# Kernel tuning notes

Measured on AMD Instinct MI355X. Metric: run time of the kernel, lower is better.

Reference implementation:

```python
"""One inference step of a 2-layer interleaved hybrid decoder (GLA / gated short-conv), post-LN DeepNorm.

Layer i uses mixer (i mod 2): layer 0 = gated linear attention (GLA, chunked, per-token causal),
layer 1 = gated short convolution (y = W_out(B * conv3(C * h))). Each layer is followed by a dense
squared-ReLU MLP. Every sub-layer is merged as x <- LayerNorm(ALPHA * x + f(x)).

Inputs:
  x_prompt  (BATCH, SEQ, D_MODEL)          new sequences, positions 0..SEQ-1
  x_sample  (DEC_BATCH, DEC_SEQ, D_MODEL)  new tokens at positions PAST_LEN..PAST_LEN+DEC_SEQ-1
  state_gla (N_GLA, DEC_BATCH, GLA_HEADS, GLA_DK_HEAD, GLA_DV_HEAD)  GLA recurrent matrix state
  state_conv (N_CONV, DEC_BATCH, CONV_WIDTH-1, D_MODEL)             last 2 conv input rows
  weights (see setup_inputs)
Returns the tuple:
  y_prompt             (BATCH, SEQ, D_MODEL)
  y_sample             (DEC_BATCH, DEC_SEQ, D_MODEL)
  new_state_gla_prompt (N_GLA, BATCH, GLA_HEADS, GLA_DK_HEAD, GLA_DV_HEAD)
  new_state_gla_sample (N_GLA, DEC_BATCH, GLA_HEADS, GLA_DK_HEAD, GLA_DV_HEAD)
  new_state_conv_prompt (N_CONV, BATCH, CONV_WIDTH-1, D_MODEL)
  new_state_conv_sample (N_CONV, DEC_BATCH, CONV_WIDTH-1, D_MODEL)
"""
import jax, jax.numpy as jnp
from jax import lax

D_MODEL = 1024
BATCH = 8
SEQ = 2048
DEPTH = 2
DEC_BATCH = 128
DEC_SEQ = 4

N_MIXERS = 2
GLA_HEADS = 4
GLA_DK = D_MODEL // 2
GLA_DV = D_MODEL
GLA_DK_HEAD = GLA_DK // GLA_HEADS
GLA_DV_HEAD = GLA_DV // GLA_HEADS
GLA_GATE_RANK = 16
GLA_TAU = 16.0
GLA_CHUNK = 64
GLA_IN = 2 * GLA_DK + 2 * GLA_DV + GLA_GATE_RANK
CONV_WIDTH = 3
D_FF = 4 * D_MODEL
N_GLA = (DEPTH + 1) // 2
N_CONV = DEPTH // 2
ALPHA = (2 * DEPTH) ** 0.25
BETA = (8 * DEPTH) ** -0.25
LN_EPS = 1e-5
RMS_EPS = 1e-6


def layer_norm(x, g, b):
    xf = x.astype(jnp.float32)
    mu = jnp.mean(xf, axis=-1, keepdims=True)
    var = jnp.mean(jnp.square(xf - mu), axis=-1, keepdims=True)
    return ((xf - mu) * lax.rsqrt(var + LN_EPS) * g.astype(jnp.float32) + b.astype(jnp.float32)).astype(x.dtype)


def gla_core(q, k, v, g, s0):
    """q,k,g: (B,T,H,dk) f32 (g = log forget gate); v: (B,T,H,dv) f32; s0: (B,H,dk,dv) f32.
    S_t = diag(exp(g_t)) S_{t-1} + k_t^T v_t ;  o_t = q_t S_t  (chunks only block the exact recurrence)."""
    bsz, t, nh, dk = q.shape
    dv = v.shape[-1]
    c = GLA_CHUNK if t % GLA_CHUNK == 0 else t
    n = t // c

    def blk(a):
        return a.reshape(bsz, n, c, nh, a.shape[-1]).transpose(0, 3, 1, 2, 4)

    q, k, v, g = blk(q), blk(k), blk(v), blk(g)
    b = jnp.cumsum(g, axis=3)
    b_last = b[..., -1:, :]
    q_dec = q * jnp.exp(b)
    k_dec = k * jnp.exp(-b)
    causal = jnp.tril(jnp.ones((c, c), dtype=bool))
    scores = jnp.where(causal, jnp.einsum('bhnid,bhnjd->bhnij', q_dec, k_dec), 0.0)
    o_intra = jnp.einsum('bhnij,bhnjv->bhniv', scores, v)
    kv = jnp.einsum('bhncd,bhncv->nbhdv', k * jnp.exp(b_last - b), v)
    decay = jnp.exp(b_last[..., 0, :]).transpose(2, 0, 1, 3)

    def step(s, inp):
        dec, kv_n = inp
        return dec[..., None] * s + kv_n, s

    s_final, s_prev = lax.scan(step, s0, (decay, kv))
    o_inter = jnp.einsum('bhncd,nbhdv->bhncv', q_dec, s_prev)
    o = (o_intra + o_inter).transpose(0, 2, 3, 1, 4).reshape(bsz, t, nh, dv)
    return o, s_final


def gla_mixer(x, s0, w_in, w_gate_up, b_gate, norm_g, w_o):
    bsz, t, _ = x.shape
    proj = x @ w_in
    q, k, v, r, gl = jnp.split(proj, [GLA_DK, 2 * GLA_DK, 2 * GLA_DK + GLA_DV, 2 * GLA_DK + 2 * GLA_DV], axis=-1)
    log_a = jax.nn.log_sigmoid((gl @ w_gate_up + b_gate).astype(jnp.float32)) / GLA_TAU
    q = q.astype(jnp.float32).reshape(bsz, t, GLA_HEADS, GLA_DK_HEAD) * (GLA_DK_HEAD ** -0.5)
    k = k.astype(jnp.float32).reshape(bsz, t, GLA_HEADS, GLA_DK_HEAD)
    v = v.astype(jnp.float32).reshape(bsz, t, GLA_HEADS, GLA_DV_HEAD)
    g = log_a.reshape(bsz, t, GLA_HEADS, GLA_DK_HEAD)
    o, s = gla_core(q, k, v, g, s0.astype(jnp.float32))
    o = o * lax.rsqrt(jnp.mean(jnp.square(o), axis=-1, keepdims=True) + RMS_EPS) * norm_g.astype(jnp.float32)
    o = o.reshape(bsz, t, GLA_DV).astype(x.dtype) * jax.nn.silu(r)
    return o @ w_o, s.astype(s0.dtype)


def conv_mixer(x, buf, w_in, w_conv, w_out):
    t = x.shape[1]
    bg, cg, h = jnp.split(x @ w_in, 3, axis=-1)
    u = cg * h
    full = jnp.concatenate([buf.astype(u.dtype), u], axis=1)
    conv = full[:, 0:t, :] * w_conv[0]
    for i in range(1, CONV_WIDTH):
        conv = conv + full[:, i:i + t, :] * w_conv[i]
    return (bg * conv) @ w_out, full[:, -(CONV_WIDTH - 1):, :].astype(buf.dtype)


def mlp(x, w_up, w_down):
    return jnp.square(jax.nn.relu(x @ w_up)) @ w_down


def trunk(x, gla_states, conv_bufs, gla_w_in, gla_w_gate_up, gla_b_gate, gla_norm_g, gla_w_o,
          conv_w_in, conv_w_conv, conv_w_out, mlp_w_up, mlp_w_down, ln1_g, ln1_b, ln2_g, ln2_b):
    new_gla, new_conv = [], []
    for i in range(DEPTH):
        j = i // N_MIXERS
        if i % N_MIXERS == 0:
            h, s = gla_mixer(x, gla_states[j], gla_w_in[j], gla_w_gate_up[j], gla_b_gate[j], gla_norm_g[j], gla_w_o[j])
            new_gla.append(s)
        else:
            h, s = conv_mixer(x, conv_bufs[j], conv_w_in[j], conv_w_conv[j], conv_w_out[j])
            new_conv.append(s)
        x = layer_norm(ALPHA * x + h, ln1_g[i], ln1_b[i])
        x = layer_norm(ALPHA * x + mlp(x, mlp_w_up[i], mlp_w_down[i]), ln2_g[i], ln2_b[i])
    return x, jnp.stack(new_gla), jnp.stack(new_conv)


def setup_inputs(seed: int = 0) -> dict:
    key = jax.random.key(seed)
    ks = jax.random.split(key, 20)
    nrm = jax.random.normal
    f32 = jnp.float32
    return {
        "x_prompt": nrm(ks[0], (BATCH, SEQ, D_MODEL), f32),
        "x_sample": nrm(ks[1], (DEC_BATCH, DEC_SEQ, D_MODEL), f32),
        "state_gla": 0.5 * nrm(ks[2], (N_GLA, DEC_BATCH, GLA_HEADS, GLA_DK_HEAD, GLA_DV_HEAD), f32),
        "state_conv": nrm(ks[3], (N_CONV, DEC_BATCH, CONV_WIDTH - 1, D_MODEL), f32),
        "gla_w_in": nrm(ks[4], (N_GLA, D_MODEL, GLA_IN), f32) * D_MODEL ** -0.5,
        "gla_w_gate_up": nrm(ks[5], (N_GLA, GLA_GATE_RANK, GLA_DK), f32) * GLA_GATE_RANK ** -0.5,
        "gla_b_gate": 0.1 * nrm(ks[6], (N_GLA, GLA_DK), f32),
        "gla_norm_g": 1.0 + 0.01 * nrm(ks[7], (N_GLA, GLA_HEADS, GLA_DV_HEAD), f32),
        "gla_w_o": nrm(ks[8], (N_GLA, GLA_DV, D_MODEL), f32) * (GLA_DV ** -0.5 * BETA),
        "conv_w_in": nrm(ks[9], (N_CONV, D_MODEL, 3 * D_MODEL), f32) * D_MODEL ** -0.5,
        "conv_w_conv": nrm(ks[10], (N_CONV, CONV_WIDTH, D_MODEL), f32) * CONV_WIDTH ** -0.5,
        "conv_w_out": nrm(ks[11], (N_CONV, D_MODEL, D_MODEL), f32) * (D_MODEL ** -0.5 * BETA),
        "mlp_w_up": nrm(ks[12], (DEPTH, D_MODEL, D_FF), f32) * D_MODEL ** -0.5,
        "mlp_w_down": nrm(ks[13], (DEPTH, D_FF, D_MODEL), f32) * (D_FF ** -0.5 * BETA),
        "ln1_g": 1.0 + 0.01 * nrm(ks[14], (DEPTH, D_MODEL), f32),
        "ln1_b": 0.01 * nrm(ks[15], (DEPTH, D_MODEL), f32),
        "ln2_g": 1.0 + 0.01 * nrm(ks[16], (DEPTH, D_MODEL), f32),
        "ln2_b": 0.01 * nrm(ks[17], (DEPTH, D_MODEL), f32),
    }


def reference(x_prompt, x_sample, state_gla, state_conv, gla_w_in, gla_w_gate_up, gla_b_gate, gla_norm_g,
              gla_w_o, conv_w_in, conv_w_conv, conv_w_out, mlp_w_up, mlp_w_down, ln1_g, ln1_b, ln2_g, ln2_b):
    weights = (gla_w_in, gla_w_gate_up, gla_b_gate, gla_norm_g, gla_w_o, conv_w_in, conv_w_conv, conv_w_out,
               mlp_w_up, mlp_w_down, ln1_g, ln1_b, ln2_g, ln2_b)
    gla0 = jnp.zeros((N_GLA, BATCH, GLA_HEADS, GLA_DK_HEAD, GLA_DV_HEAD), state_gla.dtype)
    conv0 = jnp.zeros((N_CONV, BATCH, CONV_WIDTH - 1, D_MODEL), state_conv.dtype)
    y_prompt, gla_p, conv_p = trunk(x_prompt, gla0, conv0, *weights)
    y_sample, gla_s, conv_s = trunk(x_sample, state_gla, state_conv, *weights)
    return (y_prompt, y_sample, gla_p, gla_s, conv_p, conv_s)
```

## Files before the change

kernel.hip:

```cpp
#include <hip/hip_runtime.h>
#include <hip/hip_cooperative_groups.h>
#include <cstdio>
#include <cstdint>
namespace cg = cooperative_groups;
namespace pg8 {
#define PG8_LAS __attribute__((address_space(3)))
typedef unsigned short bf16_t;
typedef short bf16x8 __attribute__((ext_vector_type(8)));
typedef float f32x4 __attribute__((ext_vector_type(4)));
typedef unsigned u32x4 __attribute__((ext_vector_type(4)));
constexpr int BM = 256, BK = 64, HALF = 128, HTB = HALF * BK * 2  , STAGE_BYTES = 8 * HTB, NXCD = 8, WGM = 8;

__host__ __device__ __forceinline__ int lds_byte(int r, int c) { const int st = (r >> 4) * 2 + (c >> 5), rr = r & 15, cc = c & 31, ob = rr * 64 + cc * 2; return st * 1024 + (ob ^ (((ob >> 9) & 1) << 5)); }
__host__ __device__ __forceinline__ void stage_rc(int b, int& R, int& C) { const int st = b / 1024, sb = b % 1024, swz = sb ^ (((sb >> 9) & 1) << 5); R = (st >> 1) * 16 + swz / 64; C = (st & 1) * 32 + (swz % 64) / 2; }
__host__ __device__ __forceinline__ int perm32(int rho) { const int n = rho >> 4, i = rho & 15; return 8 * (i >> 2) + 4 * n + (i & 3); }

struct Unit { int pm, pn; };
struct Gemm { const bf16_t* A; const bf16_t* Bt; int M, N, K; };

struct StaticOrder {
    int nM, nN, nwg, G, c;
    __host__ __device__ void init(int M, int N, int G_, int c_) { nM = M / BM; nN = N / BM; nwg = nM * nN; G = G_; c = c_; }
    __host__ __device__ bool next(int i, Unit& u) const {
        const long L = (long)i * G + c; if (L >= nwg) return false;
// ... 66 lines not shown
                            for (int e = 0; e < 4; ++e) { v0[e] = v0[e] * 0.08838834764831845f * __expf(b0[e]); v1[e] = v1[e] * 0.08838834764831845f * __expf(b1[e]); }
                            w.x = cvt_pk_bf16(v0[0], v0[1]); w.y = cvt_pk_bf16(v0[2], v0[3]); w.z = cvt_pk_bf16(v1[0], v1[1]); w.w = cvt_pk_bf16(v1[2], v1[3]);
                            *(u32x4*)(QD + (size_t)row * 512 + cl) = w;
                        } else {
                            const f32x4 l0 = *(const f32x4*)(Bc + (size_t)lrow * 512 + cl), l1 = *(const f32x4*)(Bc + (size_t)lrow * 512 + cl + 4);
                            f32x4 s0, s1;
#pragma unroll
                            for (int e = 0; e < 4; ++e) { s0[e] = v0[e] * __expf(l0[e] - b0[e]); s1[e] = v1[e] * __expf(l1[e] - b1[e]); v0[e] = v0[e] * __expf(-b0[e]); v1[e] = v1[e] * __expf(-b1[e]); }
                            w.x = cvt_pk_bf16(v0[0], v0[1]); w.y = cvt_pk_bf16(v0[2], v0[3]); w.z = cvt_pk_bf16(v1[0], v1[1]); w.w = cvt_pk_bf16(v1[2], v1[3]);
                            *(u32x4*)(KD + (size_t)row * 512 + cl) = w;
                            w.x = cvt_pk_bf16(s0[0], s0[1]); w.y = cvt_pk_bf16(s0[2], s0[3]); w.z = cvt_pk_bf16(s1[0], s1[1]); w.w = cvt_pk_bf16(s1[2], s1[3]);
                            *(u32x4*)(KS + (size_t)row * 512 + cl) = w;
                        }
                    } else {
                        const int cl = ((pn - 4) & 3) * 256 + bj * HALF + cw;
                        if (pn >= 8) {
#pragma unroll
                            for (int e = 0; e < 4; ++e) { v0[e] = v0[e] / (1.f + __expf(-v0[e])); v1[e] = v1[e] / (1.f + __expf(-v1[e])); } }
                        w.x = cvt_pk_bf16(v0[0], v0[1]); w.y = cvt_pk_bf16(v0[2], v0[3]); w.z = cvt_pk_bf16(v1[0], v1[1]); w.w = cvt_pk_bf16(v1[2], v1[3]);
                        if (pn >= 8) *(u32x4*)(RS + (size_t)row * 1024 + cl) = w; else *(u32x4*)(V + (size_t)row * 1024 + cl) = w;
                    } } }
    }
};
template <class Epi, class Sched, bool ALIGN_EPI = false, bool SP2 = false>
__device__ __forceinline__ void gemm_phase(PG8_LAS unsigned char* lds, const Gemm g, const Sched& S, const Epi& E) {
    const int tid = threadIdx.x, wid = __builtin_amdgcn_readfirstlane(tid >> 6), lane = tid & 63, wr = wid >> 2, wc = wid & 3, fr = lane & 15, fq = lane >> 4;
    const int K = g.K, nt = K / BK;
    unsigned voffA[2], voffB[2];
#pragma unroll
    for (int i = 0; i < 2; ++i) { int R, C; stage_rc(tid * 16 + i * 8192, R, C); const int Rb = Epi::PERM ? ((R & ~31) + perm32(R & 31)) : R;
        voffA[i] = (unsigned)(R * K + C) * 2u; voffB[i] = (unsigned)(Rb * K + C) * 2u; }
    const size_t kstep = (size_t)(BK * 2);
    const size_t hstep = (size_t)HALF * K * 2;
    const size_t tstep = 2 * hstep;
    const unsigned ldsw = (unsigned)wid * 1024u;
    const int aoff = lds_byte(wr * 64 + fr, fq * 8), boff = lds_byte(wc * 32 + fr, fq * 8);
#define PG8_SA(b, h) (((b) * 2 + (h)) * HTB)
#define PG8_SB(b, h) ((4 + (b) * 2 + (h)) * HTB)
#define PG8_STAGE(bufoff, gbase, voff) do { _Pragma("unroll") for (int _i = 0; _i < 2; ++_i) \
        __builtin_amdgcn_global_load_lds((const unsigned*)((const char*)(gbase) + (voff)[_i]), (PG8_LAS unsigned*)(lds + (bufoff) + ldsw + _i * 8192), 16, 0, 0); } while (0)
#define PG8_LDA(dst, b, h) do { _Pragma("unroll") for (int m = 0; m < 4; ++m) _Pragma("unroll") for (int k = 0; k < 2; ++k) dst[m][k] = *(const PG8_LAS bf16x8*)(lds + PG8_SA(b, h) + aoff + m * 2048 + k * 1024); } while (0)
#define PG8_LDB(dst, b, h) do { _Pragma("unroll") for (int n = 0; n < 2; ++n) _Pragma("unroll") for (int k = 0; k < 2; ++k) dst[n][k] = *(const PG8_LAS bf16x8*)(lds + PG8_SB(b, h) + boff + n * 2048 + k * 1024); } while (0)
#define PG8_MMA(ai, bj, At, Bt) do { __builtin_amdgcn_s_setprio(1); _Pragma("unroll") for (int m = 0; m < 4; ++m) _Pragma("unroll") for (int n = 0; n < 2; ++n) _Pragma("unroll") for (int k = 0; k < 2; ++k) \
        acc[ai][bj][m][n] = __builtin_amdgcn_mfma_f32_16x16x32_bf16(Bt[n][k], At[m][k], acc[ai][bj][m][n], 0, 0, 0); __builtin_amdgcn_s_setprio(0); } while (0)
#define PG8_WAIT_V(n) asm volatile("s_waitcnt vmcnt(" #n ")" ::: "memory")
#define PG8_WAIT_L(n) asm volatile("s_waitcnt lgkmcnt(" #n ")" ::: "memory")
#define PG8_BAR __builtin_amdgcn_s_barrier()
#define PG8_SCHED __builtin_amdgcn_sched_barrier(0)
    Unit cur, nxt; int ui = 0;
    if (!S.next(0, cur)) return;
    f32x4 acc[2][2][4][2];
#pragma unroll
    for (int a = 0; a < 2; ++a)
#pragma unroll
        for (int b = 0; b < 2; ++b)
#pragma unroll
            for (int m = 0; m < 4; ++m)
#pragma unroll
                for (int n = 0; n < 2; ++n) acc[a][b][m][n] = (f32x4){0.f, 0.f, 0.f, 0.f};
    bf16x8 At[4][2], B0[2][2], B1[2][2];
    const char* cA = (const char*)g.A + (size_t)cur.pm * tstep; const char* cB = (const char*)g.Bt + (size_t)cur.pn * tstep;
    S.a_ready(cur);
    if constexpr (SP2) {
        PG8_STAGE(PG8_SB(0, 0), cB, voffB); PG8_STAGE(PG8_SB(0, 1), cB + hstep, voffB); PG8_STAGE(PG8_SA(0, 0), cA, voffA); PG8_STAGE(PG8_SA(0, 1), cA + hstep, voffA);
        if (wr == 1) PG8_BAR;
        PG8_WAIT_V(2); PG8_BAR;
        PG8_STAGE(PG8_SB(1, 0), cB + kstep, voffB); PG8_STAGE(PG8_SA(1, 0), cA + kstep, voffA); PG8_STAGE(PG8_SB(1, 1), cB + hstep + kstep, voffB);
        PG8_WAIT_V(6); PG8_BAR;
    } else {
        PG8_STAGE(PG8_SB(0, 0), cB, voffB); PG8_STAGE(PG8_SA(0, 0), cA, voffA); PG8_STAGE(PG8_SB(0, 1), cB + hstep, voffB); PG8_STAGE(PG8_SA(0, 1), cA + hstep, voffA);
        if (wr == 1) PG8_BAR;
        PG8_WAIT_V(4); PG8_BAR;
        PG8_STAGE(PG8_SB(1, 0), cB + kstep, voffB); PG8_STAGE(PG8_SA(1, 0), cA + kstep, voffA); PG8_STAGE(PG8_SB(1, 1), cB + hstep + kstep, voffB);
        PG8_WAIT_V(6); PG8_BAR;
    }
    for (;;) {
        const bool has_next = S.next(ui + 1, nxt);
        const char* nA = has_next ? (const char*)g.A + (size_t)nxt.pm * tstep : cA; const char* nB = has_next ? (const char*)g.Bt + (size_t)nxt.pn * tstep : cB;
        for (int t = 0; t < nt; t += 2) {
            const bool last = (t == nt - 2);
            const char* a1 = cA + (size_t)(t + 1) * kstep;
            const char* a2 = last ? nA : cA + (size_t)(t + 2) * kstep; const char* b2 = last ? nB : cB + (size_t)(t + 2) * kstep;
            const char* a3 = a2 + kstep; const char* b3 = b2 + kstep;
            if (last && has_next) S.a_ready(nxt);
            if constexpr (SP2) {
            PG8_LDB(B0, 0, 0); PG8_LDB(B1, 0, 1); PG8_SCHED; PG8_LDA(At, 0, 0); PG8_STAGE(PG8_SA(1, 1), a1 + hstep, voffA);
            PG8_WAIT_V(8); PG8_WAIT_L(0); PG8_BAR; PG8_MMA(0, 0, At, B0); PG8_MMA(0, 1, At, B1); PG8_BAR; PG8_SCHED;
            PG8_LDA(At, 0, 1); PG8_STAGE(PG8_SB(0, 0), b2, voffB); PG8_STAGE(PG8_SB(0, 1), b2 + hstep, voffB); PG8_STAGE(PG8_SA(0, 0), a2, voffA);
            PG8_WAIT_V(8); PG8_WAIT_L(0); PG8_BAR; PG8_MMA(1, 0, At, B0); PG8_MMA(1, 1, At, B1); PG8_BAR; PG8_SCHED;
            PG8_LDB(B0, 1, 0); PG8_LDB(B1, 1, 1); PG8_SCHED; PG8_LDA(At, 1, 0); PG8_STAGE(PG8_SA(0, 1), a2 + hstep, voffA);
            PG8_WAIT_V(8); PG8_WAIT_L(0); PG8_BAR; PG8_MMA(0, 0, At, B0); PG8_MMA(0, 1, At, B1); PG8_BAR; PG8_SCHED;
            PG8_LDA(At, 1, 1); PG8_STAGE(PG8_SB(1, 0), b3, voffB); PG8_STAGE(PG8_SB(1, 1), b3 + hstep, voffB); PG8_STAGE(PG8_SA(1, 0), a3, voffA);
            PG8_WAIT_V(8); PG8_WAIT_L(0); PG8_BAR; PG8_MMA(1, 0, At, B0); PG8_MMA(1, 1, At, B1); PG8_BAR; PG8_SCHED;
            } else {
            PG8_LDB(B0, 0, 0); PG8_SCHED; PG8_LDA(At, 0, 0); PG8_STAGE(PG8_SA(1, 1), a1 + hstep, voffA);
            PG8_WAIT_L(8); PG8_BAR; PG8_WAIT_L(0); PG8_MMA(0, 0, At, B0); PG8_BAR; PG8_SCHED;
            PG8_LDB(B1, 0, 1); PG8_STAGE(PG8_SB(0, 0), b2, voffB);
            PG8_BAR; PG8_WAIT_L(0); PG8_MMA(0, 1, At, B1); PG8_BAR;
            PG8_LDA(At, 0, 1); PG8_STAGE(PG8_SA(0, 0), a2, voffA);
            PG8_BAR; PG8_WAIT_L(0); PG8_MMA(1, 0, At, B0); PG8_BAR; PG8_SCHED;
            PG8_STAGE(PG8_SB(0, 1), b2 + hstep, voffB);
            PG8_WAIT_V(6); PG8_BAR; PG8_MMA(1, 1, At, B1); PG8_BAR;
            PG8_LDB(B0, 1, 0); PG8_SCHED; PG8_LDA(At, 1, 0); PG8_STAGE(PG8_SA(0, 1), a2 + hstep, voffA);
            PG8_WAIT_L(8); PG8_BAR; PG8_WAIT_L(0); PG8_MMA(0, 0, At, B0); PG8_BAR; PG8_SCHED;
            PG8_LDB(B1, 1, 1); PG8_STAGE(PG8_SB(1, 0), b3, voffB);
            PG8_BAR; PG8_WAIT_L(0); PG8_MMA(0, 1, At, B1); PG8_BAR;
            PG8_LDA(At, 1, 1); PG8_STAGE(PG8_SA(1, 0), a3, voffA);
            PG8_BAR; PG8_WAIT_L(0); PG8_MMA(1, 0, At, B0); PG8_BAR; PG8_SCHED;
            PG8_STAGE(PG8_SB(1, 1), b3 + hstep, voffB);
            PG8_WAIT_V(6); PG8_BAR; PG8_MMA(1, 1, At, B1); PG8_BAR;
            }
        }
        if constexpr (ALIGN_EPI) { if (wr == 0) PG8_BAR; }
        if constexpr (!Epi::AFTER_DRAIN) { E(acc, cur, wr, wc, fr, fq); S.done(cur); }
        if (!has_next) break;
#pragma unroll
        for (int a = 0; a < 2; ++a)
#pragma unroll
            for (int b = 0; b < 2; ++b)
#pragma unroll
                for (int m = 0; m < 4; ++m)
#pragma unroll
                    for (int n = 0; n < 2; ++n) acc[a][b][m][n] = (f32x4){0.f, 0.f, 0.f, 0.f};
        cur = nxt; cA = nA; cB = nB; ++ui;
        if constexpr (ALIGN_EPI) { if (wr == 1) PG8_BAR; }
    }
    PG8_WAIT_V(0);
    if constexpr (!ALIGN_EPI) { if (wr == 0) PG8_BAR; }
    PG8_BAR;
    if constexpr (Epi::AFTER_DRAIN) { E.fused(acc, cur, wr, wc, fr, fq, lds, wid, lane); S.done(cur); }
#undef PG8_SA
#undef PG8_SB
#undef PG8_STAGE
#undef PG8_LDA
#undef PG8_LDB
#undef PG8_MMA
#undef PG8_WAIT_V
#undef PG8_WAIT_L
#undef PG8_BAR
#undef PG8_SCHED
}
}
#define LAS __attribute__((address_space(3)))
typedef unsigned short bf16;
typedef float f32x4 __attribute__((ext_vector_type(4)));
typedef short bf16x8 __attribute__((ext_vector_type(8)));
typedef unsigned v4u __attribute__((ext_vector_type(4)));
typedef unsigned v2u __attribute__((ext_vector_type(2)));

constexpr int NWAVES = 8, NT = NWAVES * 64;
constexpr int D = 1024, NP = 16384, NS = 512, M = NP + NS, FF = 4096, SEQ = 2048;
constexpr int GIN = 3088;
constexpr float ALPHA = 1.4142135623730951f, LN_EPS = 1e-5f, RMS_EPS = 1e-6f;
constexpr int LDS_BYTES = 147456;
constexpr size_t O_Y = 0, O_GLAP = 17301504, O_GLAS = 18350080, O_CONVP = 35127296, O_CONVS = 35143680;
constexpr size_t MiB = 1u << 20;
constexpr size_t WS_WGIN = 1 * MiB, WS_WCIN = 7 * MiB, WS_WO = 13 * MiB, WS_WOUT = 15 * MiB, WS_WUP0 = 17 * MiB, WS_WUP1 = 25 * MiB, WS_WDN0 = 33 * MiB, WS_WDN1 = 41 * MiB;
constexpr size_t WS_R0 = 49 * MiB;
constexpr size_t WS_R1 = 82 * MiB;
constexpr size_t WS_QD = 115 * MiB, WS_KD = WS_QD + (size_t)M * 512 * 2, WS_KS = WS_KD + (size_t)M * 512 * 2, WS_V = WS_KS + (size_t)M * 512 * 2, WS_RS = WS_V + (size_t)M * 1024 * 2;
constexpr size_t WS_H = 115 * MiB;
static_assert(WS_RS + (size_t)M * 1024 * 2 <= 256 * MiB && WS_H + (size_t)M * FF * 2 <= 256 * MiB, "ws map");

__device__ __forceinline__ float bf2f(unsigned h) { return __uint_as_float(h << 16); }
__device__ __forceinline__ unsigned f2bf(float f) { unsigned u = __builtin_bit_cast(unsigned, f); return (u + 0x7fffu + ((u >> 16) & 1u)) >> 16; }
__device__ __forceinline__ unsigned pk2(float lo, float hi) { return f2bf(lo) | (f2bf(hi) << 16); }
__device__ __forceinline__ float wave_sum(float v) {
#pragma unroll
    for (int o = 1; o < 64; o <<= 1) v += __shfl_xor(v, o);
    return v;
}
#define LDS_WAIT() asm volatile("s_waitcnt lgkmcnt(0)" ::: "memory")

__device__ __forceinline__ void transpose_item(const float* W, int K, int N, int ld, bf16* WT, LAS float* scr, int item, int lane) {
    const int nblk = N / 32, kb = item / nblk, nb = item % nblk, k0 = 64 * kb, n0 = 32 * nb;
#pragma unroll 8
    for (int i = 0; i < 32; ++i) { const int kk = 2 * i + (lane >> 5); scr[kk * 33 + (lane & 31)] = W[(size_t)(k0 + kk) * ld + n0 + (lane & 31)]; }
    LDS_WAIT(); asm volatile("" ::: "memory");
    const int c = lane & 7;
#pragma unroll
    for (int j = 0; j < 4; ++j) { const int n = (lane >> 3) + 8 * j; const LAS float* s = scr + (8 * c) * 33 + n;
        v4u o; o.x = pk2(s[0 * 33], s[1 * 33]); o.y = pk2(s[2 * 33], s[3 * 33]); o.z = pk2(s[4 * 33], s[5 * 33]); o.w = pk2(s[6 * 33], s[7 * 33]);
        *(v4u*)(WT + (size_t)(n0 + n) * K + k0 + 8 * c) = o; }
    LDS_WAIT(); asm volatile("" ::: "memory");
}

template <bool OUT_F32>
__device__ __forceinline__ void ln_row(const float* zrow, const float* g, const float* bta, void* orow, int lane) {
    const f32x4* xr = (const f32x4*)zrow + lane;
    f32x4 v[4]; float s = 0.f;
#pragma unroll
    for (int j = 0; j < 4; ++j) { v[j] = xr[64 * j]; s += (v[j].x + v[j].y) + (v[j].z + v[j].w); }
    const float mean = wave_sum(s) * (1.f / D); float s2 = 0.f;
#pragma unroll
    for (int j = 0; j < 4; ++j) { v[j] = v[j] - mean; s2 += (v[j].x * v[j].x + v[j].y * v[j].y) + (v[j].z * v[j].z + v[j].w * v[j].w); }
    const float rstd = 1.f / sqrtf(wave_sum(s2) * (1.f / D) + LN_EPS);
#pragma unroll
    for (int j = 0; j < 4; ++j) { const f32x4 gg = ((const f32x4*)g)[lane + 64 * j], bb = ((const f32x4*)bta)[lane + 64 * j]; const f32x4 o = v[j] * rstd * gg + bb;
        if (OUT_F32) ((f32x4*)orow)[lane + 64 * j] = o;
        else { v2u w; w.x = pk2(o.x, o.y); w.y = pk2(o.z, o.w); ((v2u*)orow)[lane + 64 * j] = w; } }
}
__device__ __forceinline__ float logsig(float x) { return fminf(x, 0.f) - log1pf(expf(-fabsf(x))); }

__device__ __forceinline__ void gate_item(LAS unsigned char* lds, int item, const float* xp, const float* xs, const float* w_in, const float* w_up, const float* b_gate, float* Bc, int tid) {
    LAS float* Wgl = (LAS float*)lds;
    LAS float* gl = (LAS float*)(lds + 65536);
    const int R0 = item * 64; const bool samp = R0 >= NP;
    const float* xbase = samp ? xs + (size_t)(R0 - NP) * D : xp + (size_t)R0 * D;
    for (int e = tid; e < 1024 * 16; e += NT) Wgl[e] = w_in[(size_t)(e >> 4) * GIN + 3072 + (e & 15)];
    __syncthreads();
    {
        const int r = tid >> 3, t8 = tid & 7;
        f32x4 a0 = {0.f, 0.f, 0.f, 0.f}, a1 = a0, a2 = a0, a3 = a0;
        const float* xr = xbase + (size_t)r * D;
#pragma unroll 4
        for (int it = 0; it < 32; ++it) { const int k4 = (it * 8 + t8) * 4; const f32x4 xv = *(const f32x4*)(xr + k4);
#pragma unroll
            for (int kk = 0; kk < 4; ++kk) { const LAS f32x4* wr_ = (const LAS f32x4*)(Wgl + (k4 + kk) * 16); const float xe = xv[kk];
                a0 += wr_[0] * xe; a1 += wr_[1] * xe; a2 += wr_[2] * xe; a3 += wr_[3] * xe; } }
#pragma unroll
        for (int o = 1; o < 8; o <<= 1) {
#pragma unroll
            for (int e = 0; e < 4; ++e) { a0[e] += __shfl_xor(a0[e], o); a1[e] += __shfl_xor(a1[e], o); a2[e] += __shfl_xor(a2[e], o); a3[e] += __shfl_xor(a3[e], o); } }
        if (t8 == 0) { LAS f32x4* gp = (LAS f32x4*)(gl + r * 16); gp[0] = a0; gp[1] = a1; gp[2] = a2; gp[3] = a3; }
    }
    __syncthreads();
    {
        const int c = tid; float wu[16];
#pragma unroll
        for (int j = 0; j < 16; ++j) wu[j] = w_up[j * 512 + c];
        const float bg = b_gate[c]; float run = 0.f;
        for (int r = 0; r < 64; ++r) { const LAS f32x4* gp = (const LAS f32x4*)(gl + r * 16); float pre = bg;
#pragma unroll
            for (int q = 0; q < 4; ++q) { const f32x4 gv = gp[q]; pre += gv.x * wu[4 * q] + gv.y * wu[4 * q + 1] + gv.z * wu[4 * q + 2] + gv.w * wu[4 * q + 3]; }
            const float g = logsig(pre) * 0.0625f;
            if (samp && (r & 3) == 0) run = 0.f;
            run += g; Bc[(size_t)(R0 + r) * 512 + c] = run; }
    }
    __syncthreads();
}

#define MFMA16(a, b, c) __builtin_amdgcn_mfma_f32_16x16x32_bf16((a), (b), (c), 0, 0, 0)
__device__ __forceinline__ void gla_prompt_item(LAS unsigned char* lds, int item, const bf16* QD, const bf16* KD, const bf16* KS, const bf16* V, const float* Bc, bf16* OB, float* gla_p, int tid) {
    const int wid = __builtin_amdgcn_readfirstlane(tid >> 6), lane = tid & 63, l16 = lane & 15, quad = lane >> 4;
    const int s = item & 7, h = (item >> 3) & 3, b = item >> 5;
    LAS bf16* Vt = (LAS bf16*)lds;
    LAS bf16* KSt = (LAS bf16*)(lds + 4608);
    LAS bf16* Pb = (LAS bf16*)(lds + 23040);
    LAS bf16* St = (LAS bf16*)(lds + 32256);
    f32x4 S0 = {0.f, 0.f, 0.f, 0.f}, S1 = S0;
    const int ib = wid >> 1, jb0 = (wid & 1) * 2, vb = wid & 1;
    for (int n = 0; n < 32; ++n) {
        const size_t r0 = (size_t)b * SEQ + n * 64;
        { const int j = tid >> 3, c4 = (tid & 7) * 4;
          const v2u vv = *(const v2u*)(V + (r0 + j) * 1024 + h * 256 + s * 32 + c4);
          Vt[(c4 + 0) * 72 + j] = (bf16)(vv.x & 0xffffu); Vt[(c4 + 1) * 72 + j] = (bf16)(vv.x >> 16); Vt[(c4 + 2) * 72 + j] = (bf16)(vv.y & 0xffffu); Vt[(c4 + 3) * 72 + j] = (bf16)(vv.y >> 16);
          const int c16 = (tid & 7) * 16;
          const v4u k0 = *(const v4u*)(KS + (r0 + j) * 512 + h * 128 + c16), k1 = *(const v4u*)(KS + (r0 + j) * 512 + h * 128 + c16 + 8);
#pragma unroll
          for (int e = 0; e < 4; ++e) { KSt[(c16 + 2 * e) * 72 + j] = (bf16)(k0[e] & 0xffffu); KSt[(c16 + 2 * e + 1) * 72 + j] = (bf16)(k0[e] >> 16);
                                        KSt[(c16 + 8 + 2 * e) * 72 + j] = (bf16)(k1[e] & 0xffffu); KSt[(c16 + 8 + 2 * e + 1) * 72 + j] = (bf16)(k1[e] >> 16); }
          v2u w; w.x = pk2(S0[0], S0[1]); w.y = pk2(S0[2], S0[3]); *(LAS v2u*)(St + l16 * 136 + 16 * wid + quad * 4) = w;
          w.x = pk2(S1[0], S1[1]); w.y = pk2(S1[2], S1[3]); *(LAS v2u*)(St + (16 + l16) * 136 + 16 * wid + quad * 4) = w; }
        bf16x8 qa[4];
        { const bf16* qp = QD + (r0 + ib * 16 + l16) * 512 + h * 128 + quad * 8;
#pragma unroll
          for (int kk = 0; kk < 4; ++kk) qa[kk] = *(const bf16x8*)(qp + kk * 32);
#pragma unroll
          for (int jj = 0; jj < 2; ++jj) { const int jb = jb0 + jj; f32x4 p = {0.f, 0.f, 0.f, 0.f};
              const bf16* kp = KD + (r0 + jb * 16 + l16) * 512 + h * 128 + quad * 8;
#pragma unroll
              for (int kk = 0; kk < 4; ++kk) { const bf16x8 kb = *(const bf16x8*)(kp + kk * 32); p = MFMA16(qa[kk], kb, p); }
#pragma unroll
              for (int t = 0; t < 4; ++t) { const int i = ib * 16 + quad * 4 + t, jcol = jb * 16 + l16; Pb[i * 72 + jcol] = (bf16)f2bf(jcol <= i ? p[t] : 0.f); } } }
        __syncthreads();
        { f32x4 o = {0.f, 0.f, 0.f, 0.f};
#pragma unroll
          for (int kk = 0; kk < 2; ++kk) { const bf16x8 va = *(const LAS bf16x8*)(Vt + (vb * 16 + l16) * 72 + kk * 32 + quad * 8), pbv = *(const LAS bf16x8*)(Pb + (ib * 16 + l16) * 72 + kk * 32 + quad * 8); o = MFMA16(va, pbv, o); }
#pragma unroll
          for (int kk = 0; kk < 4; ++kk) { const bf16x8 sa = *(const LAS bf16x8*)(St + (vb * 16 + l16) * 136 + kk * 32 + quad * 8); o = MFMA16(sa, qa[kk], o); }
          v2u w; w.x = pk2(o[0], o[1]); w.y = pk2(o[2], o[3]);
          *(v2u*)(OB + (r0 + ib * 16 + l16) * 1024 + h * 256 + s * 32 + vb * 16 + quad * 4) = w; }
        { const f32x4 bl = *(const f32x4*)(Bc + (r0 + 63) * 512 + h * 128 + 16 * wid + quad * 4);
#pragma unroll
          for (int t = 0; t < 4; ++t) { const float dc = __expf(bl[t]); S0[t] *= dc; S1[t] *= dc; }
#pragma unroll
          for (int kk = 0; kk < 2; ++kk) { const bf16x8 ka = *(const LAS bf16x8*)(KSt + (16 * wid + l16) * 72 + kk * 32 + quad * 8);
              const bf16x8 v0 = *(const LAS bf16x8*)(Vt + l16 * 72 + kk * 32 + quad * 8), v1 = *(const LAS bf16x8*)(Vt + (16 + l16) * 72 + kk * 32 + quad * 8);
              S0 = MFMA16(ka, v0, S0); S1 = MFMA16(ka, v1, S1); } }
        __syncthreads();
    }
    float* sp = gla_p + ((size_t)(b * 4 + h) * 128 + 16 * wid + quad * 4) * 256 + s * 32 + l16;
#pragma unroll
    for (int t = 0; t < 4; ++t) { sp[(size_t)t * 256] = S0[t]; sp[(size_t)t * 256 + 16] = S1[t]; }
}

__device__ __forceinline__ void gla_sample_item(LAS unsigned char* lds, int item, const bf16* QD, const bf16* KD, const bf16* KS, const bf16* V, const float* Bc, const float* st_in, bf16* OB, float* gla_s, int tid) {
    LAS float* qf = (LAS float*)lds;
    LAS float* kdf = qf + 512;
    LAS float* ksf = kdf + 512;
    LAS float* decf = ksf + 512;
    LAS float* Pm = decf + 128;
    LAS float* vf = Pm + 16;
    LAS float* part = vf + 1024;
    const int b = item >> 2, h = item & 3; const size_t r0 = (size_t)NP + b * 4;
    { const int i = tid >> 7, d = tid & 127; const size_t o = (r0 + i) * 512 + h * 128 + d;
      qf[tid] = bf2f(QD[o]); kdf[tid] = bf2f(KD[o]); ksf[tid] = bf2f(KS[o]);
      if (tid < 128) decf[tid] = __expf(Bc[(r0 + 3) * 512 + h * 128 + tid]);
#pragma unroll
      for (int q = 0; q < 2; ++q) { const int e = tid + q * 512, j = e >> 8, v = e & 255; vf[e] = bf2f(V[(r0 + j) * 1024 + h * 256 + v]); } }
    __syncthreads();
    if (tid < 16) { const int i = tid >> 2, j = tid & 3; float p = 0.f;
        if (j <= i) for (int d = 0; d < 128; ++d) p += qf[i * 128 + d] * kdf[j * 128 + d];
        Pm[tid] = p; }
    {
        const int v4 = (tid & 63) * 4, g = tid >> 6;
        f32x4 vv[4], pt[4];
#pragma unroll
        for (int j = 0; j < 4; ++j) { vv[j] = *(const LAS f32x4*)(vf + j * 256 + v4); pt[j] = (f32x4){0.f, 0.f, 0.f, 0.f}; }
        const size_t sbase = ((size_t)(b * 4 + h) * 128 + g * 16) * 256 + v4;
#pragma unroll 4
        for (int dd = 0; dd < 16; ++dd) { const int d = g * 16 + dd; const f32x4 s0 = *(const f32x4*)(st_in + sbase + (size_t)dd * 256);
            f32x4 sn = s0 * decf[d];
#pragma unroll
            for (int j = 0; j < 4; ++j) { pt[j] += s0 * qf[j * 128 + d]; sn += vv[j] * ksf[j * 128 + d]; }
            *(f32x4*)(gla_s + sbase + (size_t)dd * 256) = sn; }
#pragma unroll
        for (int j = 0; j < 4; ++j) *(LAS f32x4*)(part + (g * 4 + j) * 256 + v4) = pt[j];
    }
    __syncthreads();
    { const int e = tid * 2, i = e >> 8, v = e & 255; float o0 = 0.f, o1 = 0.f;
#pragma unroll
      for (int g = 0; g < 8; ++g) { o0 += part[(g * 4 + i) * 256 + v]; o1 += part[(g * 4 + i) * 256 + v + 1]; }
#pragma unroll
      for (int j = 0; j < 4; ++j) { const float p = (j <= i) ? Pm[i * 4 + j] : 0.f; o0 += p * vf[j * 256 + v]; o1 += p * vf[j * 256 + v + 1]; }
      *(unsigned*)(OB + (r0 + i) * 1024 + h * 256 + v) = pk2(o0, o1); }
    __syncthreads();
}

__device__ __forceinline__ void gnorm_row(const bf16* orow, const bf16* rsrow, const float* ng, bf16* arow, int lane) {
    const v4u o0 = *(const v4u*)(orow + lane * 16), o1 = *(const v4u*)(orow + lane * 16 + 8);
    const v4u r0 = *(const v4u*)(rsrow + lane * 16), r1 = *(const v4u*)(rsrow + lane * 16 + 8);
    float ov[16], rv[16];
#pragma unroll
    for (int e = 0; e < 4; ++e) { ov[2 * e] = bf2f(o0[e] & 0xffffu); ov[2 * e + 1] = bf2f(o0[e] >> 16); ov[8 + 2 * e] = bf2f(o1[e] & 0xffffu); ov[8 + 2 * e + 1] = bf2f(o1[e] >> 16);
                                  rv[2 * e] = bf2f(r0[e] & 0xffffu); rv[2 * e + 1] = bf2f(r0[e] >> 16); rv[8 + 2 * e] = bf2f(r1[e] & 0xffffu); rv[8 + 2 * e + 1] = bf2f(r1[e] >> 16); }
    float ss = 0.f;
#pragma unroll
    for (int e = 0; e < 16; ++e) ss += ov[e] * ov[e];
#pragma unroll
    for (int o = 1; o < 16; o <<= 1) ss += __shfl_xor(ss, o);
    const float rs = 1.f / sqrtf(ss * (1.f / 256.f) + RMS_EPS);
    v4u w0, w1;
#pragma unroll
    for (int e = 0; e < 4; ++e) { const f32x4 g0 = *(const f32x4*)(ng + lane * 16 + 4 * e);
        const float a = ov[4 * e] * rs * g0.x * rv[4 * e], b = ov[4 * e + 1] * rs * g0.y * rv[4 * e + 1], c = ov[4 * e + 2] * rs * g0.z * rv[4 * e + 2], d = ov[4 * e + 3] * rs * g0.w * rv[4 * e + 3];
        if (e < 2) { w0[2 * e] = pk2(a, b); w0[2 * e + 1] = pk2(c, d); } else { w1[2 * (e - 2)] = pk2(a, b); w1[2 * (e - 2) + 1] = pk2(c, d); } }
    *(v4u*)(arow + lane * 16) = w0; *(v4u*)(arow + lane * 16 + 8) = w1;
}

__device__ __forceinline__ void load16(const bf16* p, float (&v)[16]) {
    const v4u a = *(const v4u*)p, b = *(const v4u*)(p + 8);
#pragma unroll
    for (int e = 0; e < 4; ++e) { v[2 * e] = bf2f(a[e] & 0xffffu); v[2 * e + 1] = bf2f(a[e] >> 16); v[8 + 2 * e] = bf2f(b[e] & 0xffffu); v[8 + 2 * e + 1] = bf2f(b[e] >> 16); }
}
__device__ __forceinline__ void loadf16(const float* p, float (&v)[16]) {
#pragma unroll
    for (int e = 0; e < 4; ++e) { const f32x4 a = *(const f32x4*)(p + 4 * e); v[4 * e] = a.x; v[4 * e + 1] = a.y; v[4 * e + 2] = a.z; v[4 * e + 3] = a.w; }
}
__device__ __forceinline__ void conv_row(int row, const bf16* BCH, const float* wconv, const float* st_conv, bf16* A3, float* out, int lane) {
    const int c0 = lane * 16;
    int t, T; size_t rb; const float* hist = nullptr; float* so;
    if (row < NP) { t = row & (SEQ - 1); T = SEQ; rb = (size_t)row - t; so = out + O_CONVP + (size_t)(row >> 11) * 2 * D; }
    else { const int q = row - NP; t = q & 3; T = 4; rb = (size_t)row - t; hist = st_conv + (size_t)(q >> 2) * 2 * D; so = out + O_CONVS + (size_t)(q >> 2) * 2 * D; }
    float bgv[16], u0[16], u1[16], u2[16], a[16], b[16];
    load16(BCH + (size_t)row * 3072 + c0, bgv);
    load16(BCH + (size_t)row * 3072 + 1024 + c0, a); load16(BCH + (size_t)row * 3072 + 2048 + c0, b);
#pragma unroll
    for (int e = 0; e < 16; ++e) u2[e] = a[e] * b[e];
    if (t >= 1) { load16(BCH + (rb + t - 1) * 3072 + 1024 + c0, a); load16(BCH + (rb + t - 1) * 3072 + 2048 + c0, b);
#pragma unroll
        for (int e = 0; e < 16; ++e) u1[e] = a[e] * b[e]; }
    else if (hist) loadf16(hist + D + c0, u1);
    else {
#pragma unroll
        for (int e = 0; e < 16; ++e) u1[e] = 0.f; }
    if (t >= 2) { load16(BCH + (rb + t - 2) * 3072 + 1024 + c0, a); load16(BCH + (rb + t - 2) * 3072 + 2048 + c0, b);
#pragma unroll
        for (int e = 0; e < 16; ++e) u0[e] = a[e] * b[e]; }
    else if (hist) loadf16(hist + (size_t)t * D + c0, u0);
    else {
#pragma unroll
        for (int e = 0; e < 16; ++e) u0[e] = 0.f; }
    float w0[16], w1[16], w2[16];
    loadf16(wconv + c0, w0); loadf16(wconv + D + c0, w1); loadf16(wconv + 2 * D + c0, w2);
    v4u o0, o1;
#pragma unroll
    for (int e = 0; e < 4; ++e) {
        float r[4];
#pragma unroll
        for (int q = 0; q < 4; ++q) { const int i = 4 * e + q; r[q] = bgv[i] * (u0[i] * w0[i] + u1[i] * w1[i] + u2[i] * w2[i]); }
        if (e < 2) { o0[2 * e] = pk2(r[0], r[1]); o0[2 * e + 1] = pk2(r[2], r[3]); } else { o1[2 * (e - 2)] = pk2(r[0], r[1]); o1[2 * (e - 2) + 1] = pk2(r[2], r[3]); } }
    *(v4u*)(A3 + (size_t)row * D + c0) = o0; *(v4u*)(A3 + (size_t)row * D + c0 + 8) = o1;
    if (t >= T - 2) { float* sp = so + (size_t)(t - (T - 2)) * D + c0;
#pragma unroll
        for (int e = 0; e < 4; ++e) *(f32x4*)(sp + 4 * e) = (f32x4){u2[4 * e], u2[4 * e + 1], u2[4 * e + 2], u2[4 * e + 3]}; }
}

struct Args { const float* in[18]; float* out; unsigned char* ws; };

__global__ void __launch_bounds__(NT, 2) mega_fwd(Args args) {
    extern __shared__ __attribute__((aligned(16))) unsigned char lds_raw[];
    LAS unsigned char* lds = (LAS unsigned char*)lds_raw;
    cg::grid_group grid = cg::this_grid();
    const int tid = threadIdx.x, lane = tid & 63, wave = __builtin_amdgcn_readfirstlane(tid >> 6);
    const int G = gridDim.x, bx = blockIdx.x;
    const int gw = bx * NWAVES + wave, NGW = G * NWAVES;
    unsigned char* ws = args.ws; float* out = args.out;
    const float *x_p = args.in[0], *x_s = args.in[1], *st_gla = args.in[2], *st_conv = args.in[3], *gla_w_in = args.in[4], *gla_w_up = args.in[5], *gla_bg = args.in[6], *gla_ng = args.in[7],
                *gla_w_o = args.in[8], *conv_w_in = args.in[9], *conv_w_conv = args.in[10], *conv_w_out = args.in[11], *mlp_up = args.in[12], *mlp_dn = args.in[13],
                *ln1_g = args.in[14], *ln1_b = args.in[15], *ln2_g = args.in[16], *ln2_b = args.in[17];
    bf16 *Wgin = (bf16*)(ws + WS_WGIN), *Wcin = (bf16*)(ws + WS_WCIN), *Wo = (bf16*)(ws + WS_WO), *Wout = (bf16*)(ws + WS_WOUT);
    bf16 *Wup0 = (bf16*)(ws + WS_WUP0), *Wup1 = (bf16*)(ws + WS_WUP1), *Wdn0 = (bf16*)(ws + WS_WDN0), *Wdn1 = (bf16*)(ws + WS_WDN1);
    bf16 *R0 = (bf16*)(ws + WS_R0), *R1 = (bf16*)(ws + WS_R1);
    float* Bc = (float*)(ws + WS_R1);
    bf16 *QD = (bf16*)(ws + WS_QD), *KD = (bf16*)(ws + WS_KD), *KS = (bf16*)(ws + WS_KS), *Vb = (bf16*)(ws + WS_V), *RS = (bf16*)(ws + WS_RS), *H = (bf16*)(ws + WS_H);
    float* Z = out + O_Y;

    {
        LAS float* scr = (LAS float*)(lds + wave * 16384);
        constexpr int I_GIN = (D / 64) * (3072 / 32), I_SQ = (D / 64) * (D / 32), I_UP = (D / 64) * (FF / 32), I_DN = (FF / 64) * (D / 32);
        constexpr int NITEMS = 2 * I_GIN + 2 * I_SQ + 2 * I_UP + 2 * I_DN;
        for (int it = gw; it < NITEMS; it += NGW) {
            int r = it;
            if (r < I_GIN) { transpose_item(gla_w_in, D, 3072, GIN, Wgin, scr, r, lane); continue; } r -= I_GIN;
            if (r < I_GIN) { transpose_item(conv_w_in, D, 3072, 3072, Wcin, scr, r, lane); continue; } r -= I_GIN;
            if (r < I_SQ) { transpose_item(gla_w_o, D, D, D, Wo, scr, r, lane); continue; } r -= I_SQ;
            if (r < I_SQ) { transpose_item(conv_w_out, D, D, D, Wout, scr, r, lane); continue; } r -= I_SQ;
            if (r < I_UP) { transpose_item(mlp_up, D, FF, FF, Wup0, scr, r, lane); continue; } r -= I_UP;
            if (r < I_UP) { transpose_item(mlp_up + (size_t)D * FF, D, FF, FF, Wup1, scr, r, lane); continue; } r -= I_UP;
            if (r < I_DN) { transpose_item(mlp_dn, FF, D, D, Wdn0, scr, r, lane); continue; } r -= I_DN;
            transpose_item(mlp_dn + (size_t)D * FF, FF, D, D, Wdn1, scr, r, lane);
        }
        for (int m = gw; m < M; m += NGW) {
            const float* xr = (m < NP) ? x_p + (size_t)m * D : x_s + (size_t)(m - NP) * D;
#pragma unroll
            for (int j = 0; j < 4; ++j) { const f32x4 v = ((const f32x4*)xr)[lane + 64 * j]; v2u w; w.x = pk2(v.x, v.y); w.y = pk2(v.z, v.w); ((v2u*)(R0 + (size_t)m * D))[lane + 64 * j] = w; }
        }
        __syncthreads();
        for (int it = bx; it < M / 64; it += G) gate_item(lds, it, x_p, x_s, gla_w_in, gla_w_up, gla_bg, Bc, tid);
    }
    grid.sync();
    { pg8::Gemm g{R0, Wgin, M, 3072, D}; pg8::StaticOrder S; S.init(M, 3072, G, bx);
      pg8::EpiGlaIn E{QD, KD, KS, Vb, RS, Bc};
      pg8::gemm_phase<pg8::EpiGlaIn, pg8::StaticOrder, true, true>(lds, g, S, E); }
    grid.sync();
    {
        for (int it = bx; it < 256; it += G) gla_prompt_item(lds, it, QD, KD, KS, Vb, Bc, R0, out + O_GLAP, tid);
        for (int it = bx; it < 512; it += G) gla_sample_item(lds, it, QD, KD, KS, Vb, Bc, st_gla, R0, out + O_GLAS, tid);
    }
    grid.sync();
    for (int m = gw; m < M; m += NGW) gnorm_row(R0 + (size_t)m * D, RS + (size_t)m * D, gla_ng, R1 + (size_t)m * D, lane);
    grid.sync();
    { pg8::Gemm g{R1, Wo, M, D, D}; pg8::StaticOrder S; S.init(M, D, G, bx);
      pg8::EpiResid E{Z, x_p, x_s, nullptr, ALPHA};
      pg8::gemm_phase<pg8::EpiResid, pg8::StaticOrder, true, true>(lds, g, S, E); }
    grid.sync();
    for (int m = gw; m < M; m += NGW) ln_row<false>(Z + (size_t)m * D, ln1_g, ln1_b, R0 + (size_t)m * D, lane);
    grid.sync();
    { pg8::Gemm g{R0, Wup0, M, FF, D}; pg8::StaticOrder S; S.init(M, FF, G, bx);
      pg8::EpiStore<1> E{H, FF};
      pg8::gemm_phase<pg8::EpiStore<1>, pg8::StaticOrder, true, true>(lds, g, S, E); }
    grid.sync();
    { pg8::Gemm g{H, Wdn0, M, D, FF}; pg8::StaticOrder S; S.init(M, D, G, bx);
      pg8::EpiResid E{Z, nullptr, nullptr, R0, ALPHA};
      pg8::gemm_phase<pg8::EpiResid, pg8::StaticOrder, true, true>(lds, g, S, E); }
    grid.sync();
    for (int m = gw; m < M; m += NGW) ln_row<false>(Z + (size_t)m * D, ln2_g, ln2_b, R0 + (size_t)m * D, lane);
    grid.sync();
    { pg8::Gemm g{R0, Wcin, M, 3072, D}; pg8::StaticOrder S; S.init(M, 3072, G, bx);
      pg8::EpiStore<0> E{H, 3072};
      pg8::gemm_phase<pg8::EpiStore<0>, pg8::StaticOrder, true, true>(lds, g, S, E); }
    grid.sync();
    for (int m = gw; m < M; m += NGW) conv_row(m, H, conv_w_conv, st_conv, R1, out, lane);
    grid.sync();
    { pg8::Gemm g{R1, Wout, M, D, D}; pg8::StaticOrder S; S.init(M, D, G, bx);
      pg8::EpiResid E{Z, nullptr, nullptr, R0, ALPHA};
      pg8::gemm_phase<pg8::EpiResid, pg8::StaticOrder, true, true>(lds, g, S, E); }
    grid.sync();
    for (int m = gw; m < M; m += NGW) ln_row<false>(Z + (size_t)m * D, ln1_g + D, ln1_b + D, R0 + (size_t)m * D, lane);
    grid.sync();
    { pg8::Gemm g{R0, Wup1, M, FF, D}; pg8::StaticOrder S; S.init(M, FF, G, bx);
      pg8::EpiStore<1> E{H, FF};
      pg8::gemm_phase<pg8::EpiStore<1>, pg8::StaticOrder, true, true>(lds, g, S, E); }
    grid.sync();
    { pg8::Gemm g{H, Wdn1, M, D, FF}; pg8::StaticOrder S; S.init(M, D, G, bx);
      pg8::EpiResid E{Z, nullptr, nullptr, R0, ALPHA};
      pg8::gemm_phase<pg8::EpiResid, pg8::StaticOrder, true, true>(lds, g, S, E); }
    grid.sync();
    for (int m = gw; m < M; m += NGW) ln_row<true>(Z + (size_t)m * D, ln2_g + D, ln2_b + D, Z + (size_t)m * D, lane);
}

extern "C" void kernel_launch(void* const* d_in, const int* in_sizes, int n_in, void* d_out, int out_size, void* d_ws, size_t ws_size, hipStream_t stream) {
    static int grid = 0;
    if (grid == 0) {
        if (n_in != 18 || out_size != 35405824 || ws_size < 256 * MiB) { fprintf(stderr, "kernel_launch: unexpected shapes (n_in %d out %d ws %zu)\n", n_in, out_size, ws_size); grid = -1; return; }
        int dev = 0, cus = 0, per_cu = 0;
        hipGetDevice(&dev); hipDeviceGetAttribute(&cus, hipDeviceAttributeMultiprocessorCount, dev);
        if (hipFuncSetAttribute((const void*)mega_fwd, hipFuncAttributeMaxDynamicSharedMemorySize, LDS_BYTES) != hipSuccess) { fprintf(stderr, "kernel_launch: hipFuncSetAttribute failed\n"); grid = -1; return; }
        if (hipOccupancyMaxActiveBlocksPerMultiprocessor(&per_cu, (const void*)mega_fwd, NT, LDS_BYTES) != hipSuccess || per_cu < 1) { fprintf(stderr, "kernel_launch: occupancy query failed (%d)\n", per_cu); (void)hipGetLastError(); per_cu = 1; }
        grid = cus * (per_cu > 1 ? 1 : per_cu);
    }
    if (grid < 0) return;
    Args a{};
    for (int i = 0; i < 18; ++i) a.in[i] = (const float*)d_in[i];
    a.out = (float*)d_out; a.ws = (unsigned char*)d_ws;
    void* kargs[] = {&a};
    hipError_t e = hipLaunchCooperativeKernel((const void*)mega_fwd, dim3(grid), dim3(NT), kargs, LDS_BYTES, stream);
    if (e != hipSuccess) fprintf(stderr, "kernel_launch: cooperative launch failed: %s (grid %d)\n", hipGetErrorString(e), grid);
}
```

Baseline: 2.028 ms.

## Replace cooperative grid syncs with hierarchical per-XCD atomic barrier

```diff
diff --git a/kernel.hip b/kernel.hip
--- a/kernel.hip
+++ b/kernel.hip
@@ -242,7 +242,7 @@
 constexpr int D = 1024, NP = 16384, NS = 512, M = NP + NS, FF = 4096, SEQ = 2048;
 constexpr int GIN = 3088;
 constexpr float ALPHA = 1.4142135623730951f, LN_EPS = 1e-5f, RMS_EPS = 1e-6f;
-constexpr int LDS_BYTES = 147456;
+constexpr int LDS_BYTES = 147456, MISC_OFF = 131072 + 8192;
 constexpr size_t O_Y = 0, O_GLAP = 17301504, O_GLAS = 18350080, O_CONVP = 35127296, O_CONVS = 35143680;
 constexpr size_t MiB = 1u << 20;
 constexpr size_t WS_WGIN = 1 * MiB, WS_WCIN = 7 * MiB, WS_WO = 13 * MiB, WS_WOUT = 15 * MiB, WS_WUP0 = 17 * MiB, WS_WUP1 = 25 * MiB, WS_WDN0 = 33 * MiB, WS_WDN1 = 41 * MiB;
@@ -497,6 +497,74 @@
         for (int e = 0; e < 4; ++e) *(f32x4*)(sp + 4 * e) = (f32x4){u2[4 * e], u2[4 * e + 1], u2[4 * e + 2], u2[4 * e + 3]}; }
 }
 
+#define XB_TMO      128
+#define XB_XCNT(j)  (256  + 64 * (j))
+#define XB_XSUB(j)  (1280 + 64 * (j))
+#define XB_XGEN(j)  (2304 + 64 * (j))
+#define XB_TOP      3328
+#define XB_TOPGEN   3392
+#define XCD_BAR_WORDS 3456
+#define XB_SPIN_CAP (1u << 18)
+
+__device__ __forceinline__ unsigned xb_ld(unsigned* p)              { return __hip_atomic_load(p, __ATOMIC_RELAXED, __HIP_MEMORY_SCOPE_AGENT); }
+__device__ __forceinline__ unsigned xb_add(unsigned* p, unsigned v) { return __hip_atomic_fetch_add(p, v, __ATOMIC_RELAXED, __HIP_MEMORY_SCOPE_AGENT); }
+__device__ __forceinline__ unsigned xb_xcc_id() { return (unsigned)__builtin_amdgcn_s_getreg((3 << 11) | 20) & 0xFu; }
+#define XB_SPIN(cond, bar) do { unsigned _sp = 0; while (cond) { __builtin_amdgcn_s_sleep(1); \
+    if ((++_sp & 255u) == 0u) { if (xb_ld(&(bar)[XB_TMO])) break; if (_sp > XB_SPIN_CAP) { atomicAdd(&(bar)[XB_TMO], 1u); break; } } } } while (0)
+
+struct XcdBarrier {
+    unsigned* bar; unsigned x;
+    volatile LAS unsigned* st;
+};
+
+__device__ __forceinline__ XcdBarrier xcd_barrier_post(unsigned* bar, volatile LAS unsigned* st) {
+    XcdBarrier b; b.bar = bar; b.x = xb_xcc_id(); b.st = st;
+    if (threadIdx.x == 0) (void)xb_add(&bar[XB_XCNT(b.x)], 1u);
+    return b;
+}
+__device__ __forceinline__ void xcd_barrier_complete(unsigned* bar, unsigned x, unsigned& nloc, unsigned& nx) {
+    const unsigned G = gridDim.x * gridDim.y * gridDim.z;
+    unsigned sum, cnt, mine, sp = 0u;
+    for (;;) {
+        sum = 0u; cnt = 0u; mine = 0u;
+#pragma unroll
+        for (unsigned j = 0; j < 16; ++j) { const unsigned c = xb_ld(&bar[XB_XCNT(j)]); sum += c; cnt += (c > 0u) ? 1u : 0u; mine = (j == x) ? c : mine; }
+        if (sum == G) break;
+        __builtin_amdgcn_s_sleep(1);
+        if ((++sp & 255u) == 0u) { if (xb_ld(&bar[XB_TMO])) break; if (sp > XB_SPIN_CAP) { atomicAdd(&bar[XB_TMO], 1u); break; } }
+    }
+    nloc = mine > 0u ? mine : 1u; nx = cnt > 0u ? cnt : 1u;
+}
+
+__device__ __forceinline__ void xcd_barrier(const XcdBarrier& b) {
+    asm volatile("s_waitcnt vmcnt(0)" ::: "memory");
+    __syncthreads();
+    if (threadIdx.x == 0) {
+        unsigned* bar = b.bar;
+        __builtin_amdgcn_s_waitcnt(0);
+        unsigned nloc = b.st[0], nx = b.st[1];
+        if (nloc == 0u) { xcd_barrier_complete(bar, b.x, nloc, nx); b.st[0] = nloc; b.st[1] = nx; }
+        const unsigned old = xb_add(&bar[XB_XSUB(b.x)], 1u);
+        const unsigned gen = old / nloc;
+        if (old + 1u == (gen + 1u) * nloc) {
+            __builtin_amdgcn_fence(__ATOMIC_RELEASE, "agent");
+            asm volatile("s_waitcnt vmcnt(0)" ::: "memory");
+            const unsigned og = xb_add(&bar[XB_TOP], 1u);
+            const unsigned tg = og / nx;
+            if (og + 1u == (tg + 1u) * nx) xb_add(&bar[XB_TOPGEN], 1u);
+            else XB_SPIN(xb_ld(&bar[XB_TOPGEN]) == tg, bar);
+            __builtin_amdgcn_fence(__ATOMIC_ACQUIRE, "agent");
+            xb_add(&bar[XB_XGEN(b.x)], 1u);
+            asm volatile("s_waitcnt vmcnt(0)" ::: "memory");
+        } else {
+            XB_SPIN(xb_ld(&bar[XB_XGEN(b.x)]) == gen, bar);
+            __builtin_amdgcn_fence(__ATOMIC_ACQUIRE, "agent");
+            asm volatile("s_waitcnt vmcnt(0)" ::: "memory");
+        }
+    }
+    __syncthreads();
+}
+
 struct Args { const float* in[18]; float* out; unsigned char* ws; };
 
 __global__ void __launch_bounds__(NT, 2) mega_fwd(Args args) {
@@ -516,6 +584,11 @@
     float* Bc = (float*)(ws + WS_R1);
     bf16 *QD = (bf16*)(ws + WS_QD), *KD = (bf16*)(ws + WS_KD), *KS = (bf16*)(ws + WS_KS), *Vb = (bf16*)(ws + WS_V), *RS = (bf16*)(ws + WS_RS), *H = (bf16*)(ws + WS_H);
     float* Z = out + O_Y;
+    volatile LAS unsigned* MISC = (volatile LAS unsigned*)(lds + MISC_OFF);
+    if (tid < 32) MISC[tid] = 0u;
+    unsigned* barw = (unsigned*)ws;
+    if (bx == 0) for (int u = tid; u < XCD_BAR_WORDS; u += NT) __hip_atomic_store(barw + u, 0u, __ATOMIC_RELAXED, __HIP_MEMORY_SCOPE_AGENT);
+    __syncthreads();
 
     {
         LAS float* scr = (LAS float*)(lds + wave * 16384);
@@ -541,53 +614,54 @@
         for (int it = bx; it < M / 64; it += G) gate_item(lds, it, x_p, x_s, gla_w_in, gla_w_up, gla_bg, Bc, tid);
     }
     grid.sync();
+    const XcdBarrier xbar = xcd_barrier_post(barw, MISC + 8);
     { pg8::Gemm g{R0, Wgin, M, 3072, D}; pg8::StaticOrder S; S.init(M, 3072, G, bx);
       pg8::EpiGlaIn E{QD, KD, KS, Vb, RS, Bc};
       pg8::gemm_phase<pg8::EpiGlaIn, pg8::StaticOrder, true, true>(lds, g, S, E); }
-    grid.sync();
+    xcd_barrier(xbar);
     {
         for (int it = bx; it < 256; it += G) gla_prompt_item(lds, it, QD, KD, KS, Vb, Bc, R0, out + O_GLAP, tid);
         for (int it = bx; it < 512; it += G) gla_sample_item(lds, it, QD, KD, KS, Vb, Bc, st_gla, R0, out + O_GLAS, tid);
     }
-    grid.sync();
+    xcd_barrier(xbar);
     for (int m = gw; m < M; m += NGW) gnorm_row(R0 + (size_t)m * D, RS + (size_t)m * D, gla_ng, R1 + (size_t)m * D, lane);
-    grid.sync();
+    xcd_barrier(xbar);
     { pg8::Gemm g{R1, Wo, M, D, D}; pg8::StaticOrder S; S.init(M, D, G, bx);
       pg8::EpiResid E{Z, x_p, x_s, nullptr, ALPHA};
       pg8::gemm_phase<pg8::EpiResid, pg8::StaticOrder, true, true>(lds, g, S, E); }
-    grid.sync();
+    xcd_barrier(xbar);
     for (int m = gw; m < M; m += NGW) ln_row<false>(Z + (size_t)m * D, ln1_g, ln1_b, R0 + (size_t)m * D, lane);
-    grid.sync();
+    xcd_barrier(xbar);
     { pg8::Gemm g{R0, Wup0, M, FF, D}; pg8::StaticOrder S; S.init(M, FF, G, bx);
       pg8::EpiStore<1> E{H, FF};
       pg8::gemm_phase<pg8::EpiStore<1>, pg8::StaticOrder, true, true>(lds, g, S, E); }
-    grid.sync();
+    xcd_barrier(xbar);
     { pg8::Gemm g{H, Wdn0, M, D, FF}; pg8::StaticOrder S; S.init(M, D, G, bx);
       pg8::EpiResid E{Z, nullptr, nullptr, R0, ALPHA};
       pg8::gemm_phase<pg8::EpiResid, pg8::StaticOrder, true, true>(lds, g, S, E); }
-    grid.sync();
+    xcd_barrier(xbar);
     for (int m = gw; m < M; m += NGW) ln_row<false>(Z + (size_t)m * D, ln2_g, ln2_b, R0 + (size_t)m * D, lane);
-    grid.sync();
+    xcd_barrier(xbar);
     { pg8::Gemm g{R0, Wcin, M, 3072, D}; pg8::StaticOrder S; S.init(M, 3072, G, bx);
       pg8::EpiStore<0> E{H, 3072};
       pg8::gemm_phase<pg8::EpiStore<0>, pg8::StaticOrder, true, true>(lds, g, S, E); }
-    grid.sync();
+    xcd_barrier(xbar);
     for (int m = gw; m < M; m += NGW) conv_row(m, H, conv_w_conv, st_conv, R1, out, lane);
-    grid.sync();
+    xcd_barrier(xbar);
     { pg8::Gemm g{R1, Wout, M, D, D}; pg8::StaticOrder S; S.init(M, D, G, bx);
       pg8::EpiResid E{Z, nullptr, nullptr, R0, ALPHA};
       pg8::gemm_phase<pg8::EpiResid, pg8::StaticOrder, true, true>(lds, g, S, E); }
-    grid.sync();
+    xcd_barrier(xbar);
     for (int m = gw; m < M; m += NGW) ln_row<false>(Z + (size_t)m * D, ln1_g + D, ln1_b + D, R0 + (size_t)m * D, lane);
-    grid.sync();
+    xcd_barrier(xbar);
     { pg8::Gemm g{R0, Wup1, M, FF, D}; pg8::StaticOrder S; S.init(M, FF, G, bx);
       pg8::EpiStore<1> E{H, FF};
       pg8::gemm_phase<pg8::EpiStore<1>, pg8::StaticOrder, true, true>(lds, g, S, E); }
-    grid.sync();
+    xcd_barrier(xbar);
     { pg8::Gemm g{H, Wdn1, M, D, FF}; pg8::StaticOrder S; S.init(M, D, G, bx);
       pg8::EpiResid E{Z, nullptr, nullptr, R0, ALPHA};
       pg8::gemm_phase<pg8::EpiResid, pg8::StaticOrder, true, true>(lds, g, S, E); }
-    grid.sync();
+    xcd_barrier(xbar);
     for (int m = gw; m < M; m += NGW) ln_row<true>(Z + (size_t)m * D, ln2_g + D, ln2_b + D, Z + (size_t)m * D, lane);
 }
 
```

Result: faster. 1.678 ms (-17.3%).
